# Kernel tuning notes

Measured on AMD Instinct MI355X. Metric: run time of the kernel, lower is better.

## Reference

```python
import math
import jax, jax.numpy as jnp
from jax import lax
import numpy as np

D_MODEL = 1024
BATCH = 8
SEQ = 4096
DEPTH = 4

GRID_W = 64
NA_HEADS = 8
NA_HEAD_DIM = 64
NA_WIDTH = NA_HEADS * NA_HEAD_DIM
NA_WIN_ROWS = 8
NA_WIN_COLS = 16
NA_COL_BLOCK = NA_WIN_COLS
NA_KEY_COL_BLOCK = 2 * NA_WIN_COLS
DIFF_HEADS = 4
DIFF_HEAD_DIM = 64
DIFF_QK_WIDTH = DIFF_HEADS * 2 * DIFF_HEAD_DIM
DIFF_V_WIDTH = DIFF_HEADS * 2 * DIFF_HEAD_DIM
MLA_HEADS = 8
MLA_NOPE_DIM = 64
MLA_ROPE_DIM = 32
MLA_V_DIM = 64
MLA_Q_RANK = 384
MLA_KV_RANK = 256
MLA_WIDTH = MLA_HEADS * MLA_V_DIM
N_BRANCH = 3
BRANCH_WIDTH = 512
D_IN = 3 * NA_WIDTH + 2 * DIFF_QK_WIDTH + DIFF_V_WIDTH + MLA_Q_RANK + MLA_KV_RANK + MLA_ROPE_DIM + N_BRANCH * D_MODEL
D_FF = -(-8 * D_MODEL // (3 * 256)) * 256
ROPE_THETA = 500000.0
DIFF_ROT_DIM = DIFF_HEAD_DIM // 4
Q_BLOCK = 128
DN_ALPHA = (2 * DEPTH) ** 0.25
DN_BETA = (8 * DEPTH) ** -0.25
LN_EPS = 1e-5
RMS_EPS = 1e-6


def layer_norm(x, g, b):
    xf = x.astype(jnp.float32)
    mu = jnp.mean(xf, -1, keepdims=True)
    var = jnp.mean(jnp.square(xf - mu), -1, keepdims=True)
    return ((xf - mu) * lax.rsqrt(var + LN_EPS) * g.astype(jnp.float32) + b.astype(jnp.float32)).astype(x.dtype)


def rms_norm(x, g):
    xf = x.astype(jnp.float32)
    return (xf * lax.rsqrt(jnp.mean(xf * xf, -1, keepdims=True) + RMS_EPS) * g.astype(jnp.float32)).astype(x.dtype)


def rope(x, rot_dim):
    s = x.shape[1]
    half = rot_dim // 2
    inv_freq = jnp.exp(-math.log(ROPE_THETA) * jnp.arange(half, dtype=jnp.float32) / half)
    ang = jnp.arange(s, dtype=jnp.float32)[:, None] * inv_freq[None, :]
    cos = jnp.cos(ang)[None, :, None, :]
    sin = jnp.sin(ang)[None, :, None, :]
    xr = x[..., :rot_dim].astype(jnp.float32)
    x1, x2 = xr[..., :half], xr[..., half:]
    rot = jnp.concatenate([x1 * cos - x2 * sin, x2 * cos + x1 * sin], -1).astype(x.dtype)
    return jnp.concatenate([rot, x[..., rot_dim:]], -1)


def blocked_attention(q, k, v, scale):
    b, s, h, dq = q.shape
    nb = s // Q_BLOCK
    qb = q.reshape(b, nb, Q_BLOCK, h, dq).transpose(1, 0, 2, 3, 4)

    def one_block(qi):
        sc = jnp.einsum('bqhd,bkhd->bhqk', qi, k, preferred_element_type=jnp.float32) * scale
        p = jax.nn.softmax(sc, axis=-1).astype(v.dtype)
        return jnp.einsum('bhqk,bkhd->bqhd', p, v)

    out = lax.map(one_block, qb)
    return out.transpose(1, 0, 2, 3, 4).reshape(b, s, h, v.shape[-1])


def neighbourhood_attention(q, k, v, rpb):
    b, s, h, d = q.shape
    rows = s // GRID_W
    kr = min(NA_WIN_ROWS, rows)
    kc = NA_WIN_COLS
    ncb = GRID_W // NA_COL_BLOCK
    qg = q.reshape(b, rows, GRID_W, h, d)
    kg = k.reshape(b, rows, GRID_W, h, d)
    vg = v.reshape(b, rows, GRID_W, h, d)
    qcol = jnp.arange(GRID_W).reshape(ncb, NA_COL_BLOCK)
    kstart = jnp.clip(jnp.arange(ncb) * NA_COL_BLOCK - kc // 2, 0, GRID_W - NA_KEY_COL_BLOCK)
    kcol = kstart[:, None] + jnp.arange(NA_KEY_COL_BLOCK)[None, :]
    wstart = jnp.clip(qcol - kc // 2, 0, GRID_W - kc)
    col_valid = (kcol[:, None, :] >= wstart[:, :, None]) & (kcol[:, None, :] < wstart[:, :, None] + kc)
    dcol_idx = jnp.clip(kcol[:, None, :] - qcol[:, :, None], -(kc - 1), kc - 1) + (kc - 1)
    row_center = NA_WIN_ROWS - 1
    scale = d ** -0.5

    def one_row(r):
        rs = jnp.clip(r - kr // 2, 0, rows - kr)
        qr = lax.dynamic_index_in_dim(qg, r, axis=1, keepdims=False)
        k_rows = lax.dynamic_slice_in_dim(kg, rs, kr, axis=1)
        v_rows = lax.dynamic_slice_in_dim(vg, rs, kr, axis=1)
        kb = jnp.take(k_rows, kcol, axis=2)
        vb = jnp.take(v_rows, kcol, axis=2)
        qb = qr.reshape(b, ncb, NA_COL_BLOCK, h, d)
        sc = jnp.einsum('bnqhd,banchd->bhnqac', qb, kb, preferred_element_type=jnp.float32) * scale
        drow = rs + jnp.arange(kr) - r + row_center
        bias = rpb[:, drow][:, :, dcol_idx].transpose(0, 2, 3, 1, 4)
        sc = sc + bias[None].astype(jnp.float32)
        sc = jnp.where(col_valid[None, None, :, :, None, :], sc, -jnp.inf)
        p = jax.nn.softmax(sc, axis=(-2, -1)).astype(v.dtype)
        o = jnp.einsum('bhnqac,banchd->bnqhd', p, vb)
        return o.reshape(b, GRID_W, h, d)

    out = lax.map(one_row, jnp.arange(rows))
    return out.transpose(1, 0, 2, 3, 4).reshape(b, s, h * d)


def diff_attention(q, k, v, lam_vecs, subln_g, lam_init):
    b, s, _ = q.shape
    q = q.reshape(b, s, DIFF_HEADS, 2, DIFF_HEAD_DIM)
    k = k.reshape(b, s, DIFF_HEADS, 2, DIFF_HEAD_DIM)
    v = v.reshape(b, s, DIFF_HEADS, 2 * DIFF_HEAD_DIM)
    q1, q2 = rope(q[:, :, :, 0], DIFF_ROT_DIM), rope(q[:, :, :, 1], DIFF_ROT_DIM)
    k1, k2 = rope(k[:, :, :, 0], DIFF_ROT_DIM), rope(k[:, :, :, 1], DIFF_ROT_DIM)
    lv = lam_vecs.astype(jnp.float32)
    lam = jnp.exp(jnp.sum(lv[0] * lv[1])) - jnp.exp(jnp.sum(lv[2] * lv[3])) + lam_init
    scale = DIFF_HEAD_DIM ** -0.5
    a1 = blocked_attention(q1, k1, v, scale)
    a2 = blocked_attention(q2, k2, v, scale)
    o = a1 - lam.astype(a1.dtype) * a2
    o = rms_norm(o, subln_g) * (1.0 - lam_init)
    return o.reshape(b, s, DIFF_V_WIDTH)


def latent_attention(c_q, c_kv, k_rope, w_qb, w_kvb, q_norm_g, kv_norm_g):
    b, s, _ = c_q.shape
    q = jnp.einsum('bsr,re->bse', rms_norm(c_q, q_norm_g), w_qb).reshape(b, s, MLA_HEADS, MLA_NOPE_DIM + MLA_ROPE_DIM)
    q = jnp.concatenate([q[..., :MLA_NOPE_DIM], rope(q[..., MLA_NOPE_DIM:], MLA_ROPE_DIM)], -1)
    kv = jnp.einsum('bsr,re->bse', rms_norm(c_kv, kv_norm_g), w_kvb).reshape(b, s, MLA_HEADS, MLA_NOPE_DIM + MLA_V_DIM)
    k_nope, v = kv[..., :MLA_NOPE_DIM], kv[..., MLA_NOPE_DIM:]
    k_r = rope(k_rope[:, :, None, :], MLA_ROPE_DIM)
    k = jnp.concatenate([k_nope, jnp.broadcast_to(k_r, (b, s, MLA_HEADS, MLA_ROPE_DIM))], -1)
    o = blocked_attention(q, k, v, (MLA_NOPE_DIM + MLA_ROPE_DIM) ** -0.5)
    return o.reshape(b, s, MLA_WIDTH)


def setup_inputs(seed: int = 0) -> dict:
    key = jax.random.key(seed)
    ks = jax.random.split(key, 20)

    def nrm(k, shape, s):
        return jax.random.normal(k, shape, jnp.float32) * s

    return {
        "x": nrm(ks[0], (BATCH, SEQ, D_MODEL), 1.0),
        "ln_in_g": 1.0 + nrm(ks[1], (D_MODEL,), 0.02),
        "ln_in_b": nrm(ks[2], (D_MODEL,), 0.02),
        "w_in": nrm(ks[3], (DEPTH, D_MODEL, D_IN), D_MODEL ** -0.5),
        "b_gate": nrm(ks[4], (DEPTH, N_BRANCH * D_MODEL), 0.02),
        "na_rpb": nrm(ks[5], (DEPTH, NA_HEADS, 2 * NA_WIN_ROWS - 1, 2 * NA_WIN_COLS - 1), 0.02),
        "diff_lambda": nrm(ks[6], (DEPTH, 4, DIFF_HEAD_DIM), 0.1),
        "diff_subln_g": 1.0 + nrm(ks[7], (DEPTH, 2 * DIFF_HEAD_DIM), 0.02),
        "mla_q_norm_g": 1.0 + nrm(ks[8], (DEPTH, MLA_Q_RANK), 0.02),
        "mla_kv_norm_g": 1.0 + nrm(ks[9], (DEPTH, MLA_KV_RANK), 0.02),
        "w_mla_qb": nrm(ks[10], (DEPTH, MLA_Q_RANK, MLA_HEADS * (MLA_NOPE_DIM + MLA_ROPE_DIM)), MLA_Q_RANK ** -0.5),
        "w_mla_kvb": nrm(ks[11], (DEPTH, MLA_KV_RANK, MLA_HEADS * (MLA_NOPE_DIM + MLA_V_DIM)), MLA_KV_RANK ** -0.5),
        "w_branch": nrm(ks[12], (DEPTH, N_BRANCH, BRANCH_WIDTH, D_MODEL), BRANCH_WIDTH ** -0.5 * DN_BETA),
        "w_out": nrm(ks[13], (DEPTH, D_MODEL, D_MODEL), D_MODEL ** -0.5 * DN_BETA),
        "ln1_g": 1.0 + nrm(ks[14], (DEPTH, D_MODEL), 0.02),
        "ln1_b": nrm(ks[15], (DEPTH, D_MODEL), 0.02),
        "w_ffn_in": nrm(ks[16], (DEPTH, D_MODEL, 2 * D_FF), D_MODEL ** -0.5),
        "w_ffn_out": nrm(ks[17], (DEPTH, D_FF, D_MODEL), D_FF ** -0.5 * DN_BETA),
        "ln2_g": 1.0 + nrm(ks[18], (DEPTH, D_MODEL), 0.02),
        "ln2_b": nrm(ks[19], (DEPTH, D_MODEL), 0.02),
    }


def reference(x, ln_in_g, ln_in_b, w_in, b_gate, na_rpb, diff_lambda, diff_subln_g,
              mla_q_norm_g, mla_kv_norm_g, w_mla_qb, w_mla_kvb, w_branch, w_out,
              ln1_g, ln1_b, w_ffn_in, w_ffn_out, ln2_g, ln2_b):
    b, s, _ = x.shape
    sizes = (NA_WIDTH, NA_WIDTH, NA_WIDTH, DIFF_QK_WIDTH, DIFF_QK_WIDTH, DIFF_V_WIDTH,
             MLA_Q_RANK, MLA_KV_RANK, MLA_ROPE_DIM, N_BRANCH * D_MODEL)
    split_points = np.cumsum(sizes)[:-1].tolist()

    x = layer_norm(x, ln_in_g, ln_in_b)
    for l in range(DEPTH):
        lam_init = 0.8 - 0.6 * math.exp(-0.3 * l)
        proj = jnp.einsum('bsd,de->bse', x, w_in[l])
        (na_q, na_k, na_v, df_q, df_k, df_v, m_cq, m_ckv, m_kr, gate_pre) = jnp.split(proj, split_points, axis=-1)

        na_out = neighbourhood_attention(
            na_q.reshape(b, s, NA_HEADS, NA_HEAD_DIM), na_k.reshape(b, s, NA_HEADS, NA_HEAD_DIM),
            na_v.reshape(b, s, NA_HEADS, NA_HEAD_DIM), na_rpb[l])
        df_out = diff_attention(df_q, df_k, df_v, diff_lambda[l], diff_subln_g[l], lam_init)
        mla_out = latent_attention(m_cq, m_ckv, m_kr, w_mla_qb[l], w_mla_kvb[l],
                                   mla_q_norm_g[l], mla_kv_norm_g[l])

        gates = jax.nn.sigmoid((gate_pre + b_gate[l]).astype(jnp.float32)).astype(x.dtype)
        gates = gates.reshape(b, s, N_BRANCH, D_MODEL)
        merged = (gates[:, :, 0] * jnp.einsum('bse,ed->bsd', na_out, w_branch[l, 0])
                  + gates[:, :, 1] * jnp.einsum('bse,ed->bsd', df_out, w_branch[l, 1])
                  + gates[:, :, 2] * jnp.einsum('bse,ed->bsd', mla_out, w_branch[l, 2]))
        mix = jnp.einsum('bsd,de->bse', merged, w_out[l])
        x = layer_norm(DN_ALPHA * x + mix, ln1_g[l], ln1_b[l])

        gu = jnp.einsum('bsd,df->bsf', x, w_ffn_in[l])
        hidden = jax.nn.silu(gu[..., :D_FF]) * gu[..., D_FF:]
        ffn = jnp.einsum('bsf,fd->bsd', hidden, w_ffn_out[l])
        x = layer_norm(DN_ALPHA * x + ffn, ln2_g[l], ln2_b[l])
    return x
```

## Files before the change

kernel.hip:

```cpp
#include <hip/hip_runtime.h>
#include <hip/hip_cooperative_groups.h>
#include <cstdio>
#include <cstdint>
namespace cg = cooperative_groups;

#define LAS __attribute__((address_space(3)))
#define GAS __attribute__((address_space(1)))
typedef unsigned short bf16_t;
typedef short bf16x8 __attribute__((ext_vector_type(8)));
typedef short s16x4 __attribute__((ext_vector_type(4)));
typedef float f32x4 __attribute__((ext_vector_type(4)));
typedef float f32x16 __attribute__((ext_vector_type(16)));
typedef unsigned u32x4 __attribute__((ext_vector_type(4)));
typedef unsigned u32x2 __attribute__((ext_vector_type(2)));

constexpr int T_ALL = 32768, TC = 16384, DM = 1024, SEQ = 4096, NIN = 6912, DFF = 2816, DEPTH = 4, NCHUNK = 2;
constexpr size_t SZ_WIN = (size_t)DEPTH * NIN * 1024 * 2, SZ_WQB = (size_t)DEPTH * 768 * 384 * 2, SZ_WKVB = (size_t)DEPTH * 1024 * 256 * 2,
                 SZ_WBR = (size_t)DEPTH * 3 * 1024 * 512 * 2, SZ_WOUT = (size_t)DEPTH * 1024 * 3072 * 2, SZ_WF1 = (size_t)DEPTH * 5632 * 1024 * 2,
                 SZ_WF2 = (size_t)DEPTH * 1024 * 2816 * 2, SZ_XB = (size_t)T_ALL * 1024 * 2, SZ_PA = (size_t)TC * 1536 * 2, SZ_PD = SZ_PA,
                 SZ_MC = (size_t)TC * 768 * 2, SZ_GT = (size_t)TC * 3072 * 2, SZ_MQ = (size_t)TC * 768 * 2, SZ_MKV = (size_t)TC * 1024 * 2,
                 SZ_SSQ = (size_t)TC * 24 * 4, SZ_TD = (size_t)SEQ * 8 * 4 * 2, SZ_TM = (size_t)SEQ * 16 * 4 * 2;
constexpr size_t OFF_WIN = 0, OFF_WQB = OFF_WIN + SZ_WIN, OFF_WKVB = OFF_WQB + SZ_WQB, OFF_WBR = OFF_WKVB + SZ_WKVB, OFF_WOUT = OFF_WBR + SZ_WBR,
                 OFF_WF1 = OFF_WOUT + SZ_WOUT, OFF_WF2 = OFF_WF1 + SZ_WF1, OFF_XB = OFF_WF2 + SZ_WF2, OFF_PA = OFF_XB + SZ_XB, OFF_PD = OFF_PA + SZ_PA,
                 OFF_MC = OFF_PD + SZ_PD, OFF_GT = OFF_MC + SZ_MC, OFF_MQ = OFF_GT + SZ_GT, OFF_MKV = OFF_MQ + SZ_MQ, OFF_SSQ = OFF_MKV + SZ_MKV,
                 OFF_TD = OFF_SSQ + SZ_SSQ, OFF_TM = OFF_TD + SZ_TD, WS_END = OFF_TM + SZ_TM;
constexpr int LDS_BYTES = 132 * 1024;
static_assert((size_t)T_ALL * DFF * 2 <= SZ_PA + SZ_PD + SZ_MC + SZ_GT, "SwiGLU hidden of all tokens aliases projA|projD|mla_c|gates");
constexpr float DN_ALPHA = 1.681792830507429f;

struct Params { const float* in[20]; float* out; unsigned char* ws; float lam_init[4]; };

typedef __bf16 bf2_t __attribute__((ext_vector_type(2)));
typedef float f32x2 __attribute__((ext_vector_type(2)));
__device__ __forceinline__ unsigned cvtpk(float lo, float hi) { f32x2 v = {lo, hi}; bf2_t b = __builtin_convertvector(v, bf2_t); return __builtin_bit_cast(unsigned, b); }
__device__ __forceinline__ int otid() { int t = threadIdx.x; asm volatile("" : "+v"(t)); return t; }
__device__ __forceinline__ float bf2f(unsigned short b) { return __uint_as_float(((unsigned)b) << 16); }
__device__ __forceinline__ void st_bf4(bf16_t* p, f32x4 v) { u32x2 w; w.x = cvtpk(v[0], v[1]); w.y = cvtpk(v[2], v[3]); *(GAS u32x2*)p = w; }

constexpr int BM = 256, BK = 64, HALF = 128, HTB = HALF * BK * 2, NXCD = 8, WGM = 8;
__device__ __forceinline__ int lds_byte(int r, int c) { const int st = (r >> 4) * 2 + (c >> 5), rr = r & 15, cc = c & 31, ob = rr * 64 + cc * 2; return st * 1024 + (ob ^ (((ob >> 9) & 1) << 5)); }
__device__ __forceinline__ void stage_rc(int b, int& R, int& C) { const int st = b / 1024, sb = b % 1024, swz = sb ^ (((sb >> 9) & 1) << 5); R = (st >> 1) * 16 + swz / 64; C = (st & 1) * 32 + (swz % 64) / 2; }
struct Unit { int pm, pn; };
struct StaticOrder {
    int nM, nN, nwg, G, c;
    __device__ void init(int M, int N, int G_, int c_) { nM = M / BM; nN = N / BM; nwg = nM * nN; G = G_; c = c_; }
    __device__ bool next(int i, Unit& u) const {
        const long L = (long)i * G + c; if (L >= nwg) return false;
        int wgid = (int)L; { const int q = nwg / NXCD, r = nwg % NXCD, xcd = wgid % NXCD, off = wgid / NXCD; wgid = (xcd < r ? xcd * (q + 1) : r * (q + 1) + (xcd - r) * q) + off; }
        const int nig = WGM * nN, gid = wgid / nig, fm = gid * WGM, gsz = (nM - fm) < WGM ? (nM - fm) : WGM;
        u.pm = __builtin_amdgcn_readfirstlane(fm + ((wgid % nig) % gsz)); u.pn = __builtin_amdgcn_readfirstlane((wgid % nig) / gsz); return true;
    }
};

template <class Epi>
__device__ __forceinline__ void gemm_phase(LAS unsigned char* lds, const bf16_t* A, int lda, const bf16_t* Bt, int ldb, int M, int N, int K, const Epi& E) {
    const int tid = otid(), wid = __builtin_amdgcn_readfirstlane(tid >> 6), lane = tid & 63, wr = wid >> 2, wc = wid & 3, fr = lane & 15, fq = lane >> 4;
    int ntv_ = K / BK; asm volatile("" : "+v"(ntv_)); const int nt = __builtin_amdgcn_readfirstlane(ntv_);
    StaticOrder S; S.init(M, N, (int)gridDim.x, (int)blockIdx.x);
    unsigned voffA[2], voffB[2];
#pragma unroll
    for (int i = 0; i < 2; ++i) { int R, C; stage_rc(tid * 16 + i * 8192, R, C); voffA[i] = (unsigned)(R * lda + C) * 2u; voffB[i] = (unsigned)(R * ldb + C) * 2u; }
    const size_t kstep = (size_t)(BK * 2);
    const size_t hstepA = (size_t)HALF * lda * 2, tstepA = 2 * hstepA, hstepB = (size_t)HALF * ldb * 2, tstepB = 2 * hstepB;
    const unsigned ldsw = (unsigned)wid * 1024u;
    const int aoff = lds_byte(wr * 64 + fr, fq * 8), boff = lds_byte(wc * 32 + fr, fq * 8);
#define PG8_SA(b, h) (((b) * 2 + (h)) * HTB)
#define PG8_SB(b, h) ((4 + (b) * 2 + (h)) * HTB)
#define PG8_STAGE(bufoff, gbase, voff) do { _Pragma("unroll") for (int _i = 0; _i < 2; ++_i) \
        __builtin_amdgcn_global_load_lds((const unsigned*)((const char*)(gbase) + (voff)[_i]), (LAS unsigned*)(lds + (bufoff) + ldsw + _i * 8192), 16, 0, 0); } while (0)
#define PG8_LDA(dst, b, h) do { _Pragma("unroll") for (int m = 0; m < 4; ++m) _Pragma("unroll") for (int k = 0; k < 2; ++k) dst[m][k] = *(const LAS bf16x8*)(lds + PG8_SA(b, h) + aoff + m * 2048 + k * 1024); } while (0)
#define PG8_LDB(dst, b, h) do { _Pragma("unroll") for (int n = 0; n < 2; ++n) _Pragma("unroll") for (int k = 0; k < 2; ++k) dst[n][k] = *(const LAS bf16x8*)(lds + PG8_SB(b, h) + boff + n * 2048 + k * 1024); } while (0)
#define PG8_MMA(ai, bj, At, Bt_) do { __builtin_amdgcn_s_setprio(1); _Pragma("unroll") for (int m = 0; m < 4; ++m) _Pragma("unroll") for (int n = 0; n < 2; ++n) _Pragma("unroll") for (int k = 0; k < 2; ++k) \
        acc[ai][bj][m][n] = __builtin_amdgcn_mfma_f32_16x16x32_bf16(Bt_[n][k], At[m][k], acc[ai][bj][m][n], 0, 0, 0); __builtin_amdgcn_s_setprio(0); } while (0)
#define PG8_WAIT_V(n) asm volatile("s_waitcnt vmcnt(" #n ")" ::: "memory")
#define PG8_WAIT_L(n) asm volatile("s_waitcnt lgkmcnt(" #n ")" ::: "memory")
#define PG8_BAR __builtin_amdgcn_s_barrier()
#define PG8_SCHED __builtin_amdgcn_sched_barrier(0)
    Unit cur, nxt; int ui = 0;
    if (!S.next(0, cur)) return;
    f32x4 acc[2][2][4][2];
#pragma unroll
    for (int a = 0; a < 2; ++a)
#pragma unroll
        for (int b = 0; b < 2; ++b)
#pragma unroll
            for (int m = 0; m < 4; ++m)
#pragma unroll
                for (int n = 0; n < 2; ++n) acc[a][b][m][n] = (f32x4){0.f, 0.f, 0.f, 0.f};
    bf16x8 At[4][2], B0[2][2], B1[2][2];
    const char* cA = (const char*)A + (size_t)cur.pm * tstepA; const char* cB = (const char*)Bt + (size_t)cur.pn * tstepB;
    PG8_STAGE(PG8_SB(0, 0), cB, voffB); PG8_STAGE(PG8_SA(0, 0), cA, voffA); PG8_STAGE(PG8_SB(0, 1), cB + hstepB, voffB); PG8_STAGE(PG8_SA(0, 1), cA + hstepA, voffA);
    if (wr == 1) PG8_BAR;
    PG8_WAIT_V(4); PG8_BAR;
    PG8_STAGE(PG8_SB(1, 0), cB + kstep, voffB); PG8_STAGE(PG8_SA(1, 0), cA + kstep, voffA); PG8_STAGE(PG8_SB(1, 1), cB + hstepB + kstep, voffB);
    PG8_WAIT_V(6); PG8_BAR;
    for (;;) {
        const bool has_next = S.next(ui + 1, nxt);
        const char* nA = has_next ? (const char*)A + (size_t)nxt.pm * tstepA : cA; const char* nB = has_next ? (const char*)Bt + (size_t)nxt.pn * tstepB : cB;
#pragma unroll 1
        for (int t = 0; t < nt; t += 2) {
            const bool last = (t == nt - 2);
            const char* a1 = cA + (size_t)(t + 1) * kstep;
            const char* a2 = last ? nA : cA + (size_t)(t + 2) * kstep; const char* b2 = last ? nB : cB + (size_t)(t + 2) * kstep;
            const char* a3 = a2 + kstep; const char* b3 = b2 + kstep;
            PG8_LDB(B0, 0, 0); PG8_SCHED; PG8_LDA(At, 0, 0); PG8_STAGE(PG8_SA(1, 1), a1 + hstepA, voffA);
            PG8_WAIT_L(8); PG8_BAR; PG8_WAIT_L(0); PG8_MMA(0, 0, At, B0); PG8_BAR; PG8_SCHED;
            PG8_LDB(B1, 0, 1); PG8_STAGE(PG8_SB(0, 0), b2, voffB);
            PG8_BAR; PG8_WAIT_L(0); PG8_MMA(0, 1, At, B1); PG8_BAR;
// ... 85 lines not shown
#pragma unroll
            for (int bj = 0; bj < 2; ++bj)
#pragma unroll
                for (int n = 0; n < 2; ++n) bv[bj][n] = *(const GAS f32x4*)(bg + t * 256 + bj * HALF + n * 16 + cw);
#pragma unroll
            for (int ai = 0; ai < 2; ++ai)
#pragma unroll
                for (int m = 0; m < 4; ++m) { __builtin_amdgcn_sched_barrier(0); bf16_t* rp = gt + (size_t)(row0 + ai * HALF + m * 16) * 3072 + t * 256 + cw;
#pragma unroll
                    for (int bj = 0; bj < 2; ++bj)
#pragma unroll
                        for (int n = 0; n < 2; ++n) { f32x4 v = acc[ai][bj][m][n] + bv[bj][n];
#pragma unroll
                            for (int j = 0; j < 4; ++j) v[j] = __builtin_amdgcn_rcpf(1.0f + __expf(-v[j]));
                            st_bf4(rp + bj * HALF + n * 16, v); } }
        }
    }
};
struct EpiQ {
    bf16_t* mq; const float* ssq; const float *cm, *sm;
    __device__ __forceinline__ void operator()(const f32x4 (&acc)[2][2][4][2], const Unit& u, int wr, int wc, int fr, int fq) const {
        int row0 = u.pm * BM + wr * 64 + fr; asm volatile("" : "+v"(row0) :: "memory"); const int cw = wc * 32 + 4 * fq;
        float rr8[8];
#pragma unroll
        for (int i = 0; i < 8; ++i) { const float* sp = ssq + (size_t)(row0 + (i >> 2) * HALF + (i & 3) * 16) * 24 + fq * 4;
            const f32x4 a = *(const GAS f32x4*)sp;
            float ss = fq < 3 ? ((a[0] + a[1]) + (a[2] + a[3])) : 0.f;
            ss += __shfl_xor(ss, 16); ss += __shfl_xor(ss, 32);
            rr8[i] = rsqrtf(ss * (1.0f / 384.0f) + 1e-6f); }
#pragma unroll
        for (int ai = 0; ai < 2; ++ai)
#pragma unroll
            for (int m = 0; m < 4; ++m) { __builtin_amdgcn_sched_barrier(0); const int row = row0 + ai * HALF + m * 16; const float r = rr8[ai * 4 + m];
                bf16_t* rp = mq + (size_t)row * 768 + u.pn * 256 + cw;
#pragma unroll
                for (int bj = 0; bj < 2; ++bj) { const int G = u.pn * 8 + bj * 4 + wc; f32x4 v0 = acc[ai][bj][m][0] * r, v1 = acc[ai][bj][m][1] * r;
                    if (G % 3 == 2) { const int pos = row & (SEQ - 1); const f32x4 c4 = *(const GAS f32x4*)(cm + pos * 16 + fq * 4), s4 = *(const GAS f32x4*)(sm + pos * 16 + fq * 4);
                        const f32x4 n0 = v0 * c4 - v1 * s4, n1 = v1 * c4 + v0 * s4; v0 = n0; v1 = n1; }
                    st_bf4(rp + bj * HALF, v0); st_bf4(rp + bj * HALF + 16, v1); } }
    }
};
struct EpiKV {
    bf16_t* mkv; const float* ssq;
    __device__ __forceinline__ void operator()(const f32x4 (&acc)[2][2][4][2], const Unit& u, int wr, int wc, int fr, int fq) const {
        int row0 = u.pm * BM + wr * 64 + fr; asm volatile("" : "+v"(row0) :: "memory"); const int cw = wc * 32 + 4 * fq;
        float rr8[8];
#pragma unroll
        for (int i = 0; i < 8; ++i) { const float* sp = ssq + (size_t)(row0 + (i >> 2) * HALF + (i & 3) * 16) * 24 + 12 + (fq & 1) * 4;
            const f32x4 a = *(const GAS f32x4*)sp;
            float ss = fq < 2 ? ((a[0] + a[1]) + (a[2] + a[3])) : 0.f;
            ss += __shfl_xor(ss, 16); ss += __shfl_xor(ss, 32);
            rr8[i] = rsqrtf(ss * (1.0f / 256.0f) + 1e-6f); }
#pragma unroll
        for (int ai = 0; ai < 2; ++ai)
#pragma unroll
            for (int m = 0; m < 4; ++m) { __builtin_amdgcn_sched_barrier(0); const int row = row0 + ai * HALF + m * 16; const float r = rr8[ai * 4 + m];
                bf16_t* rp = mkv + (size_t)row * 1024 + u.pn * 256 + cw;
#pragma unroll
                for (int bj = 0; bj < 2; ++bj)
#pragma unroll
                    for (int n = 0; n < 2; ++n) st_bf4(rp + bj * HALF + n * 16, acc[ai][bj][m][n] * r); }
    }
};
struct EpiBr {
    const bf16_t* gt; bf16_t* mg;
    int br;
    __device__ __forceinline__ void operator()(const f32x4 (&acc)[2][2][4][2], const Unit& u, int wr, int wc, int fr, int fq) const {
        int row0 = u.pm * BM + wr * 64 + fr; asm volatile("" : "+v"(row0) :: "memory"); const int cw = wc * 32 + 4 * fq;
#pragma unroll
        for (int ai = 0; ai < 2; ++ai)
#pragma unroll
            for (int m = 0; m < 4; ++m) { __builtin_amdgcn_sched_barrier(0); const size_t rr_ = (size_t)(row0 + ai * HALF + m * 16); const bf16_t* gp = gt + rr_ * 3072 + br * 1024 + u.pn * 256 + cw; bf16_t* rp = mg + rr_ * 1024 + u.pn * 256 + cw;
#pragma unroll
                for (int bj = 0; bj < 2; ++bj)
#pragma unroll
                    for (int n = 0; n < 2; ++n) { bf16_t* p = rp + bj * HALF + n * 16; const u32x2 g = *(const GAS u32x2*)(gp + bj * HALF + n * 16); const f32x4 a = acc[ai][bj][m][n];
                        f32x4 v; v[0] = a[0] * __uint_as_float(g.x << 16); v[1] = a[1] * __uint_as_float(g.x & 0xffff0000u); v[2] = a[2] * __uint_as_float(g.y << 16); v[3] = a[3] * __uint_as_float(g.y & 0xffff0000u);
                        if (br > 0) { const unsigned long long pv = __hip_atomic_load((const GAS unsigned long long*)p, __ATOMIC_RELAXED, __HIP_MEMORY_SCOPE_AGENT); const unsigned lo = (unsigned)pv, hi = (unsigned)(pv >> 32);
                            v[0] += __uint_as_float(lo << 16); v[1] += __uint_as_float(lo & 0xffff0000u); v[2] += __uint_as_float(hi << 16); v[3] += __uint_as_float(hi & 0xffff0000u); }
                        st_bf4(p, v); } }
    }
};
struct EpiRes {
    float* x;
    __device__ __forceinline__ void operator()(const f32x4 (&acc)[2][2][4][2], const Unit& u, int wr, int wc, int fr, int fq) const {
        int row0 = u.pm * BM + wr * 64 + fr; asm volatile("" : "+v"(row0) :: "memory"); const int cw = wc * 32 + 4 * fq;
#pragma unroll
        for (int ai = 0; ai < 2; ++ai)
#pragma unroll
            for (int m = 0; m < 4; ++m) { __builtin_amdgcn_sched_barrier(0); float* rp = x + (size_t)(row0 + ai * HALF + m * 16) * 1024 + u.pn * 256 + cw;
#pragma unroll
                for (int bj = 0; bj < 2; ++bj)
#pragma unroll
                    for (int n = 0; n < 2; ++n) { float* p = rp + bj * HALF + n * 16; const f32x4 xv = *(const GAS f32x4*)p; *(GAS f32x4*)p = xv * DN_ALPHA + acc[ai][bj][m][n]; } }
    }
};
struct EpiF1 {
    bf16_t* hd;
    __device__ __forceinline__ void operator()(const f32x4 (&acc)[2][2][4][2], const Unit& u, int wr, int wc, int fr, int fq) const {
        int row0 = u.pm * BM + wr * 64 + fr; asm volatile("" : "+v"(row0) :: "memory"); const int cw = wc * 32 + 4 * fq;
#pragma unroll
        for (int ai = 0; ai < 2; ++ai)
#pragma unroll
            for (int m = 0; m < 4; ++m) { __builtin_amdgcn_sched_barrier(0); bf16_t* rp = hd + (size_t)(row0 + ai * HALF + m * 16) * DFF + u.pn * 128 + cw;
#pragma unroll
                for (int n = 0; n < 2; ++n) { const f32x4 g = acc[ai][0][m][n], uu = acc[ai][1][m][n]; f32x4 v;
#pragma unroll
                    for (int j = 0; j < 4; ++j) v[j] = g[j] * __builtin_amdgcn_rcpf(1.0f + __expf(-g[j])) * uu[j];
                    st_bf4(rp + n * 16, v); } }
    }
};

constexpr int SHM_V = 64 * 128 * 2, SHM_K = 64 * 128 * 2;
#define KSWZ(row, colB) ((row) * 256 + ((colB) ^ (((row) & 7) << 4)))
#define SBAR() __builtin_amdgcn_sched_barrier(0)
__device__ __forceinline__ int crow(int r, int hi) { return (r & 3) + 8 * (r >> 2) + 4 * hi; }
struct NaCtx { int vlo, vhi, wstart, qc, drow0; const LAS float* tab; };

template <int MODE>
__device__ __forceinline__ void partialSM(f32x16& p0, f32x16& p1, float& m_reg, float& mn, float& alpha, const NaCtx& na, int t, int hi) {
    constexpr float SCALE = MODE == 2 ? 0.10206207261596575f : 0.125f;
    constexpr float C = SCALE * 1.4426950408889634f;
    constexpr float THRS = 8.f / SCALE;
    if (MODE == 0) {
        const float NINF = -__builtin_inff();
        if (t < na.vlo || t >= na.vhi) {
#pragma unroll
            for (int r = 0; r < 16; ++r) { p0[r] = NINF; p1[r] = NINF; }
        } else {
            const LAS float* trow = na.tab + (na.drow0 + t) * 31 + (15 - na.qc);
#pragma unroll
            for (int q4 = 0; q4 < 4; ++q4) {
#pragma unroll
                for (int r = q4 * 4; r < q4 * 4 + 4; ++r) { const int kc = crow(r, hi); const bool ok0 = (unsigned)(kc - na.wstart) < 16u, ok1 = (unsigned)(kc + 32 - na.wstart) < 16u;
                    const float b0 = trow[ok0 ? kc : na.wstart], b1 = trow[ok1 ? kc + 32 : na.wstart];
                    p0[r] = ok0 ? p0[r] + b0 : NINF; p1[r] = ok1 ? p1[r] + b1 : NINF; }
                __builtin_amdgcn_sched_barrier(0); }
        }
    }
    float pmax = p0[0];
#pragma unroll
    for (int r = 1; r < 16; ++r) pmax = fmaxf(pmax, p0[r]);
#pragma unroll
    for (int r = 0; r < 16; ++r) pmax = fmaxf(pmax, p1[r]);
    { auto rr = __builtin_amdgcn_permlane32_swap(__float_as_uint(pmax), __float_as_uint(pmax), false, false);
      pmax = fmaxf(__uint_as_float(rr[0]), __uint_as_float(rr[1])); }
    if (__builtin_expect(__all(pmax - m_reg <= THRS), 1)) { mn = m_reg; alpha = 1.f; }
    else { mn = fmaxf(m_reg, pmax); alpha = __builtin_amdgcn_exp2f((m_reg - mn) * C); m_reg = mn; }
    const float mnC = -mn * C;
#pragma unroll
    for (int r = 0; r < 16; ++r) p0[r] = fmaf(p0[r], C, mnC);
#pragma unroll
    for (int r = 0; r < 16; ++r) p1[r] = fmaf(p1[r], C, mnC);
#pragma unroll
    for (int r = 0; r < 16; ++r) p0[r] = __builtin_amdgcn_exp2f(p0[r]);
}
__device__ __forceinline__ void finishSM(f32x16& p0, f32x16& p1, float alpha, float& l_reg, bf16x8& pa0, bf16x8& pa1, bf16x8& pa2, bf16x8& pa3) {
#pragma unroll
    for (int r = 0; r < 16; ++r) p1[r] = __builtin_amdgcn_exp2f(p1[r]);
    float ps = 0;
#pragma unroll
    for (int r = 0; r < 16; ++r) ps += p0[r];
#pragma unroll
    for (int r = 0; r < 16; ++r) ps += p1[r];
    { auto rr = __builtin_amdgcn_permlane32_swap(__float_as_uint(ps), __float_as_uint(ps), false, false);
      ps = __uint_as_float(rr[0]) + __uint_as_float(rr[1]); }
    l_reg = l_reg * alpha + ps;
#define PK4(P, BASE, OUT) do { unsigned a0 = cvtpk(P[BASE + 0], P[BASE + 1]), a1 = cvtpk(P[BASE + 2], P[BASE + 3]);   \
    unsigned b0 = cvtpk(P[BASE + 4], P[BASE + 5]), b1 = cvtpk(P[BASE + 6], P[BASE + 7]);                              \
    auto r0 = __builtin_amdgcn_permlane32_swap(a0, b0, false, false); auto r1 = __builtin_amdgcn_permlane32_swap(a1, b1, false, false); \
    u32x4 w = {r0[0], r1[0], r0[1], r1[1]}; OUT = *reinterpret_cast<bf16x8*>(&w); } while (0)
    PK4(p0, 0, pa0); PK4(p0, 8, pa1); PK4(p1, 0, pa2); PK4(p1, 8, pa3);
#undef PK4
}
template <int ND>
__device__ __forceinline__ void qkt(f32x16& p0, f32x16& p1, const char* Ks, const bf16x8* qr, int r32, int hi) {
    p0 = f32x16{}; p1 = f32x16{};
// ... 118 lines not shown
__device__ __forceinline__ void diff_item(const Params& p, int l, int item, char* lds) {
    const int xcd = item & 7, slot = item >> 3;
    const int pair = xcd * 2 + (slot >> 4), qb = slot & 15, b = pair >> 2, h = pair & 3;
    bf16_t* pd = (bf16_t*)(p.ws + OFF_PD);
    const int tid = otid(), wid = tid >> 6, lane = tid & 63, r32 = lane & 31, hi = lane >> 5;
    const float* lv = p.in[6] + (size_t)l * 256;
    float s1 = 0.f, s2 = 0.f;
    for (int i = 0; i < 64; ++i) { s1 += ((const GAS float*)lv)[i] * ((const GAS float*)lv)[64 + i]; s2 += ((const GAS float*)lv)[128 + i] * ((const GAS float*)lv)[192 + i]; }
    const float lam_init = p.lam_init[l], lam = __expf(s1) - __expf(s2) + lam_init;
    const size_t tb = (size_t)b * SEQ;
    bf16_t* Q = pd + (tb + (size_t)qb * 256) * 1536 + h * 128;
    const bf16_t* K = pd + tb * 1536 + 512 + h * 128;
    const bf16_t* V = pd + tb * 1536 + 1024 + h * 128;
    NaCtx na{};
    unsigned short* stash = (unsigned short*)(lds + 66 * 1024) + (size_t)wid * 64 * 64 + lane;
    f32x16 o[4]; float rli[16];
    attn_core<64, 128, 1, 1536, 1536, 1536, 1536, 2>(Q, K, K, V, 64, lds, o, rli, na);
#pragma unroll
    for (int d = 0; d < 4; ++d)
#pragma unroll
        for (int rr = 0; rr < 16; ++rr) { const float v = o[d][rr] * rli[rr]; stash[(d * 16 + rr) * 64] = (unsigned short)(cvtpk(v, v) & 0xffffu); }
    __syncthreads();
    attn_core<64, 128, 1, 1536, 1536, 1536, 1536, 2>(Q + 64, K + 64, K, V, 64, lds, o, rli, na);
    const float* sg = p.in[7] + (size_t)l * 128;
    float gcol[4];
#pragma unroll
    for (int d = 0; d < 4; ++d) gcol[d] = ((const GAS float*)sg)[d * 32 + r32] * (1.0f - lam_init);
    bf16_t* Ow = Q + (size_t)(wid * 32) * 1536;
#pragma unroll
    for (int rr = 0; rr < 16; ++rr) {
        float v[4]; float ss = 0.f;
#pragma unroll
        for (int d = 0; d < 4; ++d) { v[d] = bf2f(stash[(d * 16 + rr) * 64]) - lam * (o[d][rr] * rli[rr]); ss += v[d] * v[d]; }
        ss += __shfl_xor(ss, 1); ss += __shfl_xor(ss, 2); ss += __shfl_xor(ss, 4); ss += __shfl_xor(ss, 8); ss += __shfl_xor(ss, 16);
        const float rn = rsqrtf(ss * (1.0f / 128.0f) + 1e-6f);
        const int orow = crow(rr, hi);
#pragma unroll
        for (int d = 0; d < 4; ++d) { const float y = v[d] * rn * gcol[d]; ((GAS bf16_t*)Ow)[(size_t)orow * 1536 + d * 32 + r32] = (bf16_t)(cvtpk(y, y) & 0xffffu); }
    }
    __syncthreads();
}
__device__ __forceinline__ void mla_item(const Params& p, int item, char* lds) {
    const int xcd = item & 7, slot = item >> 3;
    const int pair = xcd * 4 + (slot >> 4), qb = slot & 15, b = pair >> 3, h = pair & 7;
    const int tid = otid(), wid = tid >> 6, lane = tid & 63, r32 = lane & 31, hi = lane >> 5;
    bf16_t* mc = (bf16_t*)(p.ws + OFF_MC); const bf16_t* mq = (const bf16_t*)(p.ws + OFF_MQ); const bf16_t* mkv = (const bf16_t*)(p.ws + OFF_MKV);
    const size_t tb = (size_t)b * SEQ;
    const bf16_t* Q = mq + (tb + (size_t)qb * 256) * 768 + h * 96;
    const bf16_t* K1 = mkv + tb * 1024 + h * 128;
    const bf16_t* K2 = mc + tb * 768 + 640;
    const bf16_t* V = K1 + 64;
    NaCtx na{};
    f32x16 o[2]; float rli[16];
    attn_core<96, 64, 2, 768, 1024, 768, 1024, 2>(Q, K1, K2, V, 64, lds, o, rli, na);
    bf16_t* Ow = mc + (tb + (size_t)qb * 256 + wid * 32) * 768 + h * 64;
#pragma unroll
    for (int rr = 0; rr < 16; ++rr) { const int orow = crow(rr, hi);
#pragma unroll
        for (int d = 0; d < 2; ++d) { const float v = o[d][rr] * rli[rr]; ((GAS bf16_t*)Ow)[(size_t)orow * 768 + d * 32 + r32] = (bf16_t)(cvtpk(v, v) & 0xffffu); } }
    __syncthreads();
}

struct MapId { __device__ __forceinline__ int operator()(int n) const { return n; } };
struct MapIn { __device__ __forceinline__ int operator()(int n) const { return n < 3744 ? n : (n < 3840 ? -1 : n - 96); } };
struct MapF1 { __device__ __forceinline__ int operator()(int n) const { const int pt = n >> 8, r = n & 255; return r < 128 ? pt * 128 + r : DFF + pt * 128 + (r - 128); } };
template <class Map>
__device__ __forceinline__ void prep_w(const float* __restrict__ src, int Ks, int Ns, bf16_t* __restrict__ dst, int Nd, int Kd, const float* __restrict__ kscale, Map map, float* tile) {
    const int tid = otid(), tx = tid & 63, ty = tid >> 6, nk = Kd / 64, ntile = (Nd / 64) * nk;
    for (int t = blockIdx.x; t < ntile; t += gridDim.x) {
        const int n0 = (t / nk) * 64, k0 = (t % nk) * 64;
        const int ns = map(n0 + tx);
#pragma unroll
        for (int j = 0; j < 8; ++j) { const int kl = ty + 8 * j, ks = (k0 + kl) % Ks; float v = 0.f;
            if (ns >= 0) { v = ((const GAS float*)src)[(size_t)ks * Ns + ns]; if (kscale) v *= ((const GAS float*)kscale)[ks]; }
            tile[kl * 65 + tx] = v; }
        __syncthreads();
        const int kx = (tid & 31) * 2, ny = tid >> 5;
#pragma unroll
        for (int j = 0; j < 4; ++j) { const int nl = ny + 16 * j;
            *(GAS unsigned*)(dst + (size_t)(n0 + nl) * Kd + k0 + kx) = cvtpk(tile[kx * 65 + nl], tile[(kx + 1) * 65 + nl]); }
        __syncthreads();
    }
}
__device__ __forceinline__ void ln_rows(const float* src, float* dstf, bf16_t* dstb, const float* __restrict__ g, const float* __restrict__ bta, int row0, int nrows) {
    const int tid_ = otid(); const int lane = tid_ & 63, wv = blockIdx.x * 8 + (tid_ >> 6), nw = gridDim.x * 8;
    f32x4 gv[4], bv[4];
#pragma unroll
    for (int i = 0; i < 4; ++i) { gv[i] = *(const GAS f32x4*)(g + i * 256 + lane * 4); bv[i] = *(const GAS f32x4*)(bta + i * 256 + lane * 4); }
    for (int r = wv; r < nrows; r += nw) {
        const size_t ro = (size_t)(row0 + r) * 1024;
        f32x4 v[4]; float s = 0.f;
#pragma unroll
        for (int i = 0; i < 4; ++i) { v[i] = *(const GAS f32x4*)(src + ro + i * 256 + lane * 4); s += (v[i][0] + v[i][1]) + (v[i][2] + v[i][3]); }
#pragma unroll
        for (int k = 1; k < 64; k <<= 1) s += __shfl_xor(s, k);
        const float mu = s * (1.0f / 1024.0f); float q = 0.f;
#pragma unroll
        for (int i = 0; i < 4; ++i) { v[i] = v[i] - mu; q += (v[i][0] * v[i][0] + v[i][1] * v[i][1]) + (v[i][2] * v[i][2] + v[i][3] * v[i][3]); }
#pragma unroll
        for (int k = 1; k < 64; k <<= 1) q += __shfl_xor(q, k);
        const float rstd = rsqrtf(q * (1.0f / 1024.0f) + 1e-5f);
#pragma unroll
        for (int i = 0; i < 4; ++i) { const f32x4 y = v[i] * rstd * gv[i] + bv[i]; *(GAS f32x4*)(dstf + ro + i * 256 + lane * 4) = y;
            if (dstb) st_bf4(dstb + ro + i * 256 + lane * 4, y); }
    }
}

#ifndef PHMASK
#define PHMASK 0xffff
#endif
#define WSP(T_, off) ((T_*)(wsb + (off)))
__device__ __forceinline__ void gsync(cg::grid_group& g) { asm volatile("s_waitcnt vmcnt(0)" ::: "memory"); g.sync(); __builtin_amdgcn_fence(__ATOMIC_ACQUIRE, "agent"); }
__global__ __launch_bounds__(512, 2) void fwd_megakernel(Params p) {
    extern __shared__ __attribute__((aligned(16))) unsigned char shm[];
    cg::grid_group grid = cg::this_grid();
    LAS unsigned char* ldsg = (LAS unsigned char*)shm;
    char* lds = (char*)shm;
    if (PHMASK & 512) {
        unsigned char* wsb = p.ws;
        float* tile = (float*)shm;
        for (int l = 0; l < DEPTH; ++l) {
            prep_w(p.in[3] + (size_t)l * 1024 * 6816, 1024, 6816, WSP(bf16_t, OFF_WIN) + (size_t)l * NIN * 1024, NIN, 1024, nullptr, MapIn(), tile);
            prep_w(p.in[10] + (size_t)l * 384 * 768, 384, 768, WSP(bf16_t, OFF_WQB) + (size_t)l * 768 * 384, 768, 384, p.in[8] + l * 384, MapId(), tile);
            prep_w(p.in[11] + (size_t)l * 256 * 1024, 256, 1024, WSP(bf16_t, OFF_WKVB) + (size_t)l * 1024 * 256, 1024, 256, p.in[9] + l * 256, MapId(), tile);
            for (int i = 0; i < 3; ++i)
                prep_w(p.in[12] + ((size_t)l * 3 + i) * 512 * 1024, 512, 1024, WSP(bf16_t, OFF_WBR) + ((size_t)l * 3 + i) * 1024 * 512, 1024, 512, nullptr, MapId(), tile);
            prep_w(p.in[13] + (size_t)l * 1024 * 1024, 1024, 1024, WSP(bf16_t, OFF_WOUT) + (size_t)l * 1024 * 3072, 1024, 3072, nullptr, MapId(), tile);
            prep_w(p.in[16] + (size_t)l * 1024 * 5632, 1024, 5632, WSP(bf16_t, OFF_WF1) + (size_t)l * 5632 * 1024, 5632, 1024, nullptr, MapF1(), tile);
            prep_w(p.in[17] + (size_t)l * 2816 * 1024, 2816, 1024, WSP(bf16_t, OFF_WF2) + (size_t)l * 1024 * 2816, 1024, 2816, nullptr, MapId(), tile);
        }
        const int gtid = blockIdx.x * 512 + otid(), gn = gridDim.x * 512;
        const float nlt = -13.122363377404328f;
        float* cd = WSP(float, OFF_TD); float* sd = cd + SEQ * 8; float* cm = WSP(float, OFF_TM); float* sm = cm + SEQ * 16;
        for (int i = gtid; i < SEQ * 8; i += gn) { const int pos = i >> 3, f = i & 7; const float inv = expf(nlt * (float)f / 8.0f), ang = (float)pos * inv; ((GAS float*)cd)[i] = cosf(ang); ((GAS float*)sd)[i] = sinf(ang); }
        for (int i = gtid; i < SEQ * 16; i += gn) { const int pos = i >> 4, f = i & 15; const float inv = expf(nlt * (float)f / 16.0f), ang = (float)pos * inv; ((GAS float*)cm)[i] = cosf(ang); ((GAS float*)sm)[i] = sinf(ang); }
        ln_rows(p.in[0], p.out, WSP(bf16_t, OFF_XB), p.in[1], p.in[2], 0, T_ALL);
    }
    gsync(grid);
    for (int step = 0; step < DEPTH * 13; ++step) {
      const int l = step / 13, ls = step % 13, nsub = ls == 4 ? 2 : 1;
      for (int sub = 0; sub < nsub; ++sub) {
        int ck, ph;
        if (ls < 4) { ck = 0; ph = ls; } else if (ls == 4) { ck = sub; ph = sub == 0 ? 4 : 0; } else if (ls < 9) { ck = 1; ph = ls - 4; } else { ck = 0; ph = ls - 4; }
        const size_t tok0 = ls < 9 ? (size_t)ck * TC : 0;
        const int mrows = ls < 9 ? TC : T_ALL;
        unsigned wlo_ = (unsigned)(uintptr_t)p.ws, whi_ = (unsigned)((uintptr_t)p.ws >> 32); asm volatile("" : "+v"(wlo_), "+v"(whi_));
        unsigned char* wsb = (unsigned char*)(((uintptr_t)(unsigned)__builtin_amdgcn_readfirstlane((int)whi_) << 32) | (uintptr_t)(unsigned)__builtin_amdgcn_readfirstlane((int)wlo_));
        switch (ph) {
        case 0: if (PHMASK & 1) {
            float* cd = WSP(float, OFF_TD); float* cm = WSP(float, OFF_TM);
            EpiIn E{WSP(bf16_t, OFF_PA), WSP(bf16_t, OFF_PD), WSP(bf16_t, OFF_MC), WSP(bf16_t, OFF_GT), WSP(float, OFF_SSQ), p.in[4] + (size_t)l * 3072, cd, cd + SEQ * 8, cm, cm + SEQ * 16};
            gemm_phase(ldsg, WSP(bf16_t, OFF_XB) + tok0 * 1024, 1024, WSP(bf16_t, OFF_WIN) + (size_t)l * NIN * 1024, 1024, TC, NIN, 1024, E);
        } break;
        case 1: if (PHMASK & 2) {
            if (PHMASK & 1024) { EpiKV E{WSP(bf16_t, OFF_MKV), WSP(float, OFF_SSQ)}; gemm_phase(ldsg, WSP(bf16_t, OFF_MC) + 384, 768, WSP(bf16_t, OFF_WKVB) + (size_t)l * 1024 * 256, 256, TC, 1024, 256, E); }
            if (PHMASK & 2048) { float* cm = WSP(float, OFF_TM); EpiQ E{WSP(bf16_t, OFF_MQ), WSP(float, OFF_SSQ), cm, cm + SEQ * 16}; gemm_phase(ldsg, WSP(bf16_t, OFF_MC), 768, WSP(bf16_t, OFF_WQB) + (size_t)l * 768 * 384, 384, TC, 768, 384, E); }
            __syncthreads();
            if (PHMASK & 4096) for (int it = blockIdx.x; it < 512; it += gridDim.x) na_item(p, l, it, lds);
        } break;
        case 2: if (PHMASK & 4) {
            if (PHMASK & 8192) for (int it = blockIdx.x; it < 256; it += gridDim.x) diff_item(p, l, it, lds);
            if (PHMASK & 16384) for (int it = blockIdx.x; it < 512; it += gridDim.x) mla_item(p, it, lds);
        } break;
        case 3: if (PHMASK & 8) {
            for (int i = 0; i < 3; ++i) {
                const bf16_t* A = i == 0 ? WSP(bf16_t, OFF_PA) : (i == 1 ? WSP(bf16_t, OFF_PD) : WSP(bf16_t, OFF_MC)); const int lda = i == 2 ? 768 : 1536;
                EpiBr E{WSP(bf16_t, OFF_GT), WSP(bf16_t, OFF_MKV), i};
                gemm_phase(ldsg, A, lda, WSP(bf16_t, OFF_WBR) + ((size_t)l * 3 + i) * 1024 * 512, 512, TC, 1024, 512, E);
            }
        } break;
        case 4: case 7: if (PHMASK & 16) {
            EpiRes E{p.out + tok0 * 1024};
            const bf16_t* A = ph == 4 ? WSP(bf16_t, OFF_MKV) : WSP(bf16_t, OFF_PA); const int ld = ph == 4 ? 1024 : DFF, ldb_ = ph == 4 ? 3072 : DFF, kk = ph == 4 ? 1024 : DFF;
            const bf16_t* B = ph == 4 ? WSP(bf16_t, OFF_WOUT) + (size_t)l * 1024 * 3072 : WSP(bf16_t, OFF_WF2) + (size_t)l * 1024 * DFF;
            gemm_phase(ldsg, A, ld, B, ldb_, mrows, 1024, kk, E);
        } break;
        case 5: case 8: if (PHMASK & 32) {
            const float* g = ph == 5 ? p.in[14] : p.in[18]; const float* bb = ph == 5 ? p.in[15] : p.in[19];
            ln_rows(p.out, p.out, WSP(bf16_t, OFF_XB), g + l * 1024, bb + l * 1024, (int)tok0, mrows);
        } break;
        case 6: if (PHMASK & 64) {
            EpiF1 E{WSP(bf16_t, OFF_PA)};
            gemm_phase(ldsg, WSP(bf16_t, OFF_XB) + tok0 * 1024, 1024, WSP(bf16_t, OFF_WF1) + (size_t)l * 5632 * 1024, 1024, mrows, 5632, 1024, E);
        } break;
        }
      }
      gsync(grid);
    }
}

extern "C" void kernel_launch(void* const* d_in, const int* in_sizes, int n_in, void* d_out, int out_size, void* d_ws, size_t ws_size, hipStream_t stream) {
    static int grid = 0;
    if (grid == 0) {
        if (n_in != 20 || in_sizes[0] != T_ALL * DM || out_size != T_ALL * DM || ws_size < WS_END) {
            fprintf(stderr, "kernel_launch: unexpected shapes / workspace (n_in %d, ws %zu, need %zu)\n", n_in, ws_size, (size_t)WS_END); grid = -1; return; }
        int dev = 0, cus = 0, per_cu = 0;
        hipGetDevice(&dev); hipDeviceGetAttribute(&cus, hipDeviceAttributeMultiprocessorCount, dev);
        if (hipFuncSetAttribute((const void*)fwd_megakernel, hipFuncAttributeMaxDynamicSharedMemorySize, LDS_BYTES) != hipSuccess) { fprintf(stderr, "kernel_launch: hipFuncSetAttribute failed\n"); grid = -1; return; }
        if (hipOccupancyMaxActiveBlocksPerMultiprocessor(&per_cu, (const void*)fwd_megakernel, 512, LDS_BYTES) != hipSuccess || per_cu < 1) { fprintf(stderr, "kernel_launch: occupancy query gave %d\n", per_cu); per_cu = 1; }
        (void)hipGetLastError();
        grid = cus;
    }
    if (grid < 0) return;
    Params p{};
    for (int i = 0; i < 20; ++i) p.in[i] = (const float*)d_in[i];
    p.out = (float*)d_out; p.ws = (unsigned char*)d_ws;
    for (int l = 0; l < 4; ++l) p.lam_init[l] = (float)(0.8 - 0.6 * exp(-0.3 * (double)l));
    void* args[] = {&p};
    hipError_t e = hipLaunchCooperativeKernel((const void*)fwd_megakernel, dim3(grid), dim3(512), args, LDS_BYTES, stream);
    if (e != hipSuccess) fprintf(stderr, "kernel_launch: cooperative launch failed: %s (grid %d)\n", hipGetErrorString(e), grid);
}
```

Measured before the change: 13.41 ms.

## Defer LayerNorm application into residual GEMM epilogue using saved row statistics

LayerNorm passes now only compute per-row mean and rstd plus the bf16 copy, skipping the fp32 normalized write except at the final layer. The residual epilogue of the following output/FFN GEMM re-reads the un-normalized residual, applies the stored stats with gamma/beta, then adds alpha*x plus the GEMM result. This removes one full fp32 write of the residual stream per LayerNorm, in exchange for extra gamma/beta/stat loads and arithmetic in the epilogue. An opaque zero offset on the input pointers is used, apparently to stop the compiler from folding the pointer selection.

```diff
diff --git a/kernel.hip b/kernel.hip
--- a/kernel.hip
+++ b/kernel.hip
@@ -23,7 +23,7 @@
 constexpr size_t OFF_WIN = 0, OFF_WQB = OFF_WIN + SZ_WIN, OFF_WKVB = OFF_WQB + SZ_WQB, OFF_WBR = OFF_WKVB + SZ_WKVB, OFF_WOUT = OFF_WBR + SZ_WBR,
                  OFF_WF1 = OFF_WOUT + SZ_WOUT, OFF_WF2 = OFF_WF1 + SZ_WF1, OFF_XB = OFF_WF2 + SZ_WF2, OFF_PA = OFF_XB + SZ_XB, OFF_PD = OFF_PA + SZ_PA,
                  OFF_MC = OFF_PD + SZ_PD, OFF_GT = OFF_MC + SZ_MC, OFF_MQ = OFF_GT + SZ_GT, OFF_MKV = OFF_MQ + SZ_MQ, OFF_SSQ = OFF_MKV + SZ_MKV,
-                 OFF_TD = OFF_SSQ + SZ_SSQ, OFF_TM = OFF_TD + SZ_TD, WS_END = OFF_TM + SZ_TM;
+                 OFF_TD = OFF_SSQ + SZ_SSQ, OFF_TM = OFF_TD + SZ_TD, OFF_ST = OFF_TM + SZ_TM, WS_END = OFF_ST + (size_t)T_ALL * 2 * 4;
 constexpr int LDS_BYTES = 132 * 1024;
 static_assert((size_t)T_ALL * DFF * 2 <= SZ_PA + SZ_PD + SZ_MC + SZ_GT, "SwiGLU hidden of all tokens aliases projA|projD|mla_c|gates");
 constexpr float DN_ALPHA = 1.681792830507429f;
@@ -275,17 +275,23 @@
     }
 };
 struct EpiRes {
-    float* x;
+    const float* xs; float* xd; const float* st; const float* g; const float* b;
     __device__ __forceinline__ void operator()(const f32x4 (&acc)[2][2][4][2], const Unit& u, int wr, int wc, int fr, int fq) const {
         int row0 = u.pm * BM + wr * 64 + fr; asm volatile("" : "+v"(row0) :: "memory"); const int cw = wc * 32 + 4 * fq;
 #pragma unroll
-        for (int ai = 0; ai < 2; ++ai)
-#pragma unroll
-            for (int m = 0; m < 4; ++m) { __builtin_amdgcn_sched_barrier(0); float* rp = x + (size_t)(row0 + ai * HALF + m * 16) * 1024 + u.pn * 256 + cw;
-#pragma unroll
-                for (int bj = 0; bj < 2; ++bj)
-#pragma unroll
-                    for (int n = 0; n < 2; ++n) { float* p = rp + bj * HALF + n * 16; const f32x4 xv = *(const GAS f32x4*)p; *(GAS f32x4*)p = xv * DN_ALPHA + acc[ai][bj][m][n]; } }
+        for (int bj = 0; bj < 2; ++bj) {
+            f32x4 gv[2], bv[2];
+#pragma unroll
+            for (int n = 0; n < 2; ++n) { gv[n] = *(const GAS f32x4*)(g + u.pn * 256 + cw + bj * HALF + n * 16); bv[n] = *(const GAS f32x4*)(b + u.pn * 256 + cw + bj * HALF + n * 16); }
+#pragma unroll
+            for (int ai = 0; ai < 2; ++ai)
+#pragma unroll
+                for (int m = 0; m < 4; ++m) { __builtin_amdgcn_sched_barrier(0); const size_t row = (size_t)(row0 + ai * HALF + m * 16); const size_t ro = row * 1024 + u.pn * 256 + cw + bj * HALF;
+                    const f32x2 ms = *(const GAS f32x2*)(st + row * 2);
+#pragma unroll
+                    for (int n = 0; n < 2; ++n) { const size_t o = ro + n * 16; const f32x4 xv = *(const GAS f32x4*)(xs + o);
+                        const f32x4 xn = (xv - ms[0]) * ms[1] * gv[n] + bv[n]; *(GAS f32x4*)(xd + o) = xn * DN_ALPHA + acc[ai][bj][m][n]; } }
+        }
     }
 };
 struct EpiF1 {
@@ -570,7 +576,7 @@
         __syncthreads();
     }
 }
-__device__ __forceinline__ void ln_rows(const float* src, float* dstf, bf16_t* dstb, const float* __restrict__ g, const float* __restrict__ bta, int row0, int nrows) {
+__device__ __forceinline__ void ln_rows(const float* src, float* dstf, bf16_t* dstb, float* stats, const float* __restrict__ g, const float* __restrict__ bta, int row0, int nrows) {
     const int tid_ = otid(); const int lane = tid_ & 63, wv = blockIdx.x * 8 + (tid_ >> 6), nw = gridDim.x * 8;
     f32x4 gv[4], bv[4];
 #pragma unroll
@@ -589,8 +595,9 @@
         for (int k = 1; k < 64; k <<= 1) q += __shfl_xor(q, k);
         const float rstd = rsqrtf(q * (1.0f / 1024.0f) + 1e-5f);
 #pragma unroll
-        for (int i = 0; i < 4; ++i) { const f32x4 y = v[i] * rstd * gv[i] + bv[i]; *(GAS f32x4*)(dstf + ro + i * 256 + lane * 4) = y;
+        for (int i = 0; i < 4; ++i) { const f32x4 y = v[i] * rstd * gv[i] + bv[i]; if (dstf) *(GAS f32x4*)(dstf + ro + i * 256 + lane * 4) = y;
             if (dstb) st_bf4(dstb + ro + i * 256 + lane * 4, y); }
+        if (stats && lane == 0) { f32x2 ms; ms[0] = mu; ms[1] = rstd; *(GAS f32x2*)(stats + (size_t)(row0 + r) * 2) = ms; }
     }
 }
 
@@ -622,11 +629,12 @@
         float* cd = WSP(float, OFF_TD); float* sd = cd + SEQ * 8; float* cm = WSP(float, OFF_TM); float* sm = cm + SEQ * 16;
         for (int i = gtid; i < SEQ * 8; i += gn) { const int pos = i >> 3, f = i & 7; const float inv = expf(nlt * (float)f / 8.0f), ang = (float)pos * inv; ((GAS float*)cd)[i] = cosf(ang); ((GAS float*)sd)[i] = sinf(ang); }
         for (int i = gtid; i < SEQ * 16; i += gn) { const int pos = i >> 4, f = i & 15; const float inv = expf(nlt * (float)f / 16.0f), ang = (float)pos * inv; ((GAS float*)cm)[i] = cosf(ang); ((GAS float*)sm)[i] = sinf(ang); }
-        ln_rows(p.in[0], p.out, WSP(bf16_t, OFF_XB), p.in[1], p.in[2], 0, T_ALL);
+        ln_rows(p.in[0], nullptr, WSP(bf16_t, OFF_XB), WSP(float, OFF_ST), p.in[1], p.in[2], 0, T_ALL);
     }
     gsync(grid);
     for (int step = 0; step < DEPTH * 13; ++step) {
       const int l = step / 13, ls = step % 13, nsub = ls == 4 ? 2 : 1;
+      int zv_ = 0; asm volatile("" : "+v"(zv_)); const int zop = __builtin_amdgcn_readfirstlane(zv_);
       for (int sub = 0; sub < nsub; ++sub) {
         int ck, ph;
         if (ls < 4) { ck = 0; ph = ls; } else if (ls == 4) { ck = sub; ph = sub == 0 ? 4 : 0; } else if (ls < 9) { ck = 1; ph = ls - 4; } else { ck = 0; ph = ls - 4; }
@@ -637,7 +645,7 @@
         switch (ph) {
         case 0: if (PHMASK & 1) {
             float* cd = WSP(float, OFF_TD); float* cm = WSP(float, OFF_TM);
-            EpiIn E{WSP(bf16_t, OFF_PA), WSP(bf16_t, OFF_PD), WSP(bf16_t, OFF_MC), WSP(bf16_t, OFF_GT), WSP(float, OFF_SSQ), p.in[4] + (size_t)l * 3072, cd, cd + SEQ * 8, cm, cm + SEQ * 16};
+            EpiIn E{WSP(bf16_t, OFF_PA), WSP(bf16_t, OFF_PD), WSP(bf16_t, OFF_MC), WSP(bf16_t, OFF_GT), WSP(float, OFF_SSQ), p.in[4 + zop] + (size_t)l * 3072, cd, cd + SEQ * 8, cm, cm + SEQ * 16};
             gemm_phase(ldsg, WSP(bf16_t, OFF_XB) + tok0 * 1024, 1024, WSP(bf16_t, OFF_WIN) + (size_t)l * NIN * 1024, 1024, TC, NIN, 1024, E);
         } break;
         case 1: if (PHMASK & 2) {
@@ -658,14 +666,16 @@
             }
         } break;
         case 4: case 7: if (PHMASK & 16) {
-            EpiRes E{p.out + tok0 * 1024};
+            const float* lg = ph == 7 ? p.in[14 + zop] + l * 1024 : (l == 0 ? p.in[1 + zop] : p.in[18 + zop] + (l - 1) * 1024); const float* lb = ph == 7 ? p.in[15 + zop] + l * 1024 : (l == 0 ? p.in[2 + zop] : p.in[19 + zop] + (l - 1) * 1024);
+            EpiRes E{((ph == 4 && l == 0) ? p.in[0 + zop] : (const float*)p.out) + tok0 * 1024, p.out + tok0 * 1024, WSP(float, OFF_ST) + tok0 * 2, lg, lb};
             const bf16_t* A = ph == 4 ? WSP(bf16_t, OFF_MKV) : WSP(bf16_t, OFF_PA); const int ld = ph == 4 ? 1024 : DFF, ldb_ = ph == 4 ? 3072 : DFF, kk = ph == 4 ? 1024 : DFF;
             const bf16_t* B = ph == 4 ? WSP(bf16_t, OFF_WOUT) + (size_t)l * 1024 * 3072 : WSP(bf16_t, OFF_WF2) + (size_t)l * 1024 * DFF;
             gemm_phase(ldsg, A, ld, B, ldb_, mrows, 1024, kk, E);
         } break;
         case 5: case 8: if (PHMASK & 32) {
-            const float* g = ph == 5 ? p.in[14] : p.in[18]; const float* bb = ph == 5 ? p.in[15] : p.in[19];
-            ln_rows(p.out, p.out, WSP(bf16_t, OFF_XB), g + l * 1024, bb + l * 1024, (int)tok0, mrows);
+            const float* g = ph == 5 ? p.in[14 + zop] : p.in[18 + zop]; const float* bb = ph == 5 ? p.in[15 + zop] : p.in[19 + zop];
+            const bool fin = (ph == 8 && l == DEPTH - 1);
+            ln_rows(p.out, fin ? p.out : nullptr, fin ? nullptr : WSP(bf16_t, OFF_XB), fin ? nullptr : WSP(float, OFF_ST), g + l * 1024, bb + l * 1024, (int)tok0, mrows);
         } break;
         case 6: if (PHMASK & 64) {
             EpiF1 E{WSP(bf16_t, OFF_PA)};
```

Measured after the change: 13.13 ms. -2.1%, faster.
